# Kernel optimization log

Measured on AMD Instinct MI355X. Metric: run time of the kernel, lower is better.

Reference implementation:

```python
import math
import jax, jax.numpy as jnp
from jax import lax
import numpy as np

D_MODEL = 1024
BATCH = 2
SEQ = 8192
DEPTH = 2

HEAD_DIM = 64
GRID_W = 64
RMS_EPS = 1e-6
NEG = -1e30
A_PATTERNS = ((128, 1), (512, 4), (2048, 16))
A_GROUPS = 3
A_HEADS = 4
A_W = A_GROUPS * A_HEADS * HEAD_DIM
A_OUT = A_HEADS * HEAD_DIM
B_HEADS = 8
B_W = B_HEADS * HEAD_DIM
B_WIN_ROWS = 8
B_WIN_COLS = 16
B_QCOLS = 16
B_KCOLS = 32
C_Q_HEADS = 8
C_KV_HEADS = 2
C_QW = C_Q_HEADS * HEAD_DIM
C_KVW = C_KV_HEADS * HEAD_DIM
C_QBLOCK = 128
ROPE_THETA = 10000.0
ROPE_AXIS_DIM = HEAD_DIM // 2
T5_BUCKETS = 32
T5_MAX_DIST = 1024
N_BRANCH = 3
GATE_W = N_BRANCH * D_MODEL
IN_SIZES = (A_W, A_W, A_W, B_W, B_W, B_W, C_QW, C_KVW, C_KVW, GATE_W)
IN_W = sum(IN_SIZES)
D_FF = math.ceil(8 * D_MODEL / 3 / 256) * 256


def rms_norm(x, g):
    xf = x.astype(jnp.float32)
    y = xf * lax.rsqrt(jnp.mean(xf * xf, axis=-1, keepdims=True) + RMS_EPS)
    return (y * g.astype(jnp.float32)).astype(x.dtype)


def t5_bucket(rel):
    half = T5_BUCKETS // 2
    max_exact = half // 2
    ret = jnp.where(rel > 0, half, 0)
    n = jnp.abs(rel)
    nf = jnp.maximum(n, 1).astype(jnp.float32)
    large = max_exact + (jnp.log(nf / max_exact) / math.log(T5_MAX_DIST / max_exact)
                         * (half - max_exact)).astype(jnp.int32)
    large = jnp.minimum(large, half - 1)
    return ret + jnp.where(n < max_exact, n, large)


def t5_dilated_bias(table_g, window, rate):
    R = window // (2 * rate)
    i = jnp.arange(R)[:, None]
    j = jnp.arange(3 * R)[None, :]
    rel = (j - R - i) * rate
    return jnp.transpose(table_g[t5_bucket(rel)], (2, 0, 1)).astype(jnp.float32)


def dilated_window_attn(q, k, v, bias, window, rate):
    B, S, H, hd = q.shape
    R = window // (2 * rate)
    L = S // rate
    nb = -(-L // R)
    Lp = nb * R

    def to_sub(t):
        t = t.reshape(B, L, rate, H, hd).transpose(0, 2, 1, 3, 4)
        return jnp.pad(t, ((0, 0), (0, 0), (0, Lp - L), (0, 0), (0, 0)))

    def key_blocks(t):
        tp = jnp.pad(to_sub(t), ((0, 0), (0, 0), (R, R), (0, 0), (0, 0)))
        tp = tp.reshape(B, rate, nb + 2, R, H, hd)
        return jnp.concatenate([tp[:, :, :-2], tp[:, :, 1:-1], tp[:, :, 2:]], axis=3)

    qs = to_sub(q).reshape(B, rate, nb, R, H, hd)
    kb, vb = key_blocks(k), key_blocks(v)
    s = jnp.einsum('brnqhd,brnkhd->brnhqk', qs, kb,
                   preferred_element_type=jnp.float32) * (hd ** -0.5) + bias
    i = jnp.arange(R)[:, None]
    j = jnp.arange(3 * R)[None, :]
    in_win = jnp.abs(j - R - i) <= R
    kpos = jnp.arange(nb)[:, None] * R + jnp.arange(3 * R)[None, :] - R
    valid = (kpos >= 0) & (kpos < L)
    mask = in_win[None, :, :] & valid[:, None, :]
    s = jnp.where(mask[:, None], s, NEG)
    m = jnp.max(s, axis=-1, keepdims=True)
    e = jnp.exp(s - m)
    den = jnp.sum(e, axis=-1, keepdims=True)
    p = (e / den).astype(v.dtype)
    lse = (m + jnp.log(den))[..., 0]
    o = jnp.einsum('brnhqk,brnkhd->brnqhd', p, vb)
    o = o.reshape(B, rate, Lp, H, hd)[:, :, :L].transpose(0, 2, 1, 3, 4).reshape(B, S, H, hd)
    lse = lse.transpose(0, 1, 2, 4, 3).reshape(B, rate, Lp, H)[:, :, :L]
    lse = lse.transpose(0, 2, 1, 3).reshape(B, S, H)
    return o, lse


def neighbourhood_attn(q, k, v, rpb):
    B, S, H, hd = q.shape
    rows = S // GRID_W
    kh = min(B_WIN_ROWS, rows)
    qg = q.reshape(B, rows, GRID_W, H, hd)
    kg = k.reshape(B, rows, GRID_W, H, hd)
    vg = v.reshape(B, rows, GRID_W, H, hd)
    n_cb = GRID_W // B_QCOLS
    mb = jnp.arange(n_cb)
    cs = jnp.clip(mb * B_QCOLS - B_WIN_COLS // 2, 0, GRID_W - B_KCOLS)
    kcol = cs[:, None] + jnp.arange(B_KCOLS)[None, :]
    qcol = mb[:, None] * B_QCOLS + jnp.arange(B_QCOLS)[None, :]
    c0 = jnp.clip(qcol - B_WIN_COLS // 2, 0, GRID_W - B_WIN_COLS)
    col_ok = (kcol[:, None, :] >= c0[..., None]) & (kcol[:, None, :] < c0[..., None] + B_WIN_COLS)
    dc_idx = jnp.clip(kcol[:, None, :] - qcol[..., None] + B_WIN_COLS - 1, 0, 2 * B_WIN_COLS - 2)
    scale = hd ** -0.5

    def one_row(i):
        rs = jnp.clip(i - kh // 2, 0, rows - kh)
        kr = lax.dynamic_slice_in_dim(kg, rs, kh, axis=1)[:, :, kcol]
        vr = lax.dynamic_slice_in_dim(vg, rs, kh, axis=1)[:, :, kcol]
        qr = lax.dynamic_index_in_dim(qg, i, axis=1, keepdims=False).reshape(B, n_cb, B_QCOLS, H, hd)
        s = jnp.einsum('bmqhd,bamchd->bhmqac', qr, kr, preferred_element_type=jnp.float32) * scale
        dr_idx = rs + jnp.arange(kh) - i + B_WIN_ROWS - 1
        bias = rpb[:, dr_idx[None, None, :, None], dc_idx[:, :, None, :]]
        s = jnp.where(col_ok[:, :, None, :], s + bias.astype(jnp.float32), NEG)
        p = jax.nn.softmax(s.reshape(B, H, n_cb, B_QCOLS, kh * B_KCOLS), axis=-1)
        p = p.reshape(B, H, n_cb, B_QCOLS, kh, B_KCOLS).astype(v.dtype)
        o = jnp.einsum('bhmqac,bamchd->bmqhd', p, vr)
        return o.reshape(B, GRID_W, H, hd)

    o = lax.map(one_row, jnp.arange(rows))
    return o.transpose(1, 0, 2, 3, 4).reshape(B, S, H, hd)


def axial_rope_tables(S):
    t = jnp.arange(S)
    inv = ROPE_THETA ** (-jnp.arange(0, ROPE_AXIS_DIM, 2, dtype=jnp.float32) / ROPE_AXIS_DIM)
    ang_r = (t // GRID_W).astype(jnp.float32)[:, None] * inv[None, :]
    ang_c = (t % GRID_W).astype(jnp.float32)[:, None] * inv[None, :]
    return jnp.cos(ang_r), jnp.sin(ang_r), jnp.cos(ang_c), jnp.sin(ang_c)


def rotate(x, cos, sin):
    x1, x2 = jnp.split(x, 2, axis=-1)
    c = cos[None, :, None, :]
    s = sin[None, :, None, :]
    return jnp.concatenate([x1 * c - x2 * s, x1 * s + x2 * c], axis=-1)


def apply_axial_rope(x, tabs):
    cos_r, sin_r, cos_c, sin_c = tabs
    xf = x.astype(jnp.float32)
    out = jnp.concatenate([rotate(xf[..., :ROPE_AXIS_DIM], cos_r, sin_r),
                           rotate(xf[..., ROPE_AXIS_DIM:], cos_c, sin_c)], axis=-1)
    return out.astype(x.dtype)


def gqa_blocked(q, k, v):
    B, S, Hq, hd = q.shape
    Hkv = k.shape[2]
    G = Hq // Hkv
    nqb = S // C_QBLOCK
    qb = q.reshape(B, nqb, C_QBLOCK, Hkv, G, hd).transpose(1, 0, 2, 3, 4, 5)
    scale = hd ** -0.5

    def blk(qi):
        s = jnp.einsum('bqkgd,bskd->bkgqs', qi, k, preferred_element_type=jnp.float32) * scale
        p = jax.nn.softmax(s, axis=-1).astype(v.dtype)
        return jnp.einsum('bkgqs,bskd->bqkgd', p, v)

    o = lax.map(blk, qb)
    return o.transpose(1, 0, 2, 3, 4, 5).reshape(B, S, Hq, hd)


def hybrid_layer(x, t5_biases, rope_tabs, g1, w_in, qk_g, rpb, p_a, p_b, p_c, w_o, g2, w_up, w_down):
    B, S, D = x.shape
    h = rms_norm(x, g1)
    z = h @ w_in
    cuts = np.cumsum(IN_SIZES)[:-1].tolist()
    qa, ka, va, qb, kb, vb, qc, kc, vc, zg = jnp.split(z, cuts, axis=-1)
    qa = rms_norm(qa.reshape(B, S, A_GROUPS, A_HEADS, HEAD_DIM), qk_g[0])
    ka = rms_norm(ka.reshape(B, S, A_GROUPS, A_HEADS, HEAD_DIM), qk_g[1])
    va = va.reshape(B, S, A_GROUPS, A_HEADS, HEAD_DIM)
    outs, lses = [], []
    for g, (win, rate) in enumerate(A_PATTERNS):
        o_g, l_g = dilated_window_attn(qa[:, :, g], ka[:, :, g], va[:, :, g], t5_biases[g], win, rate)
        outs.append(o_g)
        lses.append(l_g)
    wts = jax.nn.softmax(jnp.stack(lses, axis=2), axis=2)
    o_a = jnp.sum(wts[..., None].astype(x.dtype) * jnp.stack(outs, axis=2), axis=2).reshape(B, S, A_OUT)
    qb = rms_norm(qb.reshape(B, S, B_HEADS, HEAD_DIM), qk_g[2])
    kb = rms_norm(kb.reshape(B, S, B_HEADS, HEAD_DIM), qk_g[3])
    o_b = neighbourhood_attn(qb, kb, vb.reshape(B, S, B_HEADS, HEAD_DIM), rpb).reshape(B, S, B_W)
    qc = apply_axial_rope(rms_norm(qc.reshape(B, S, C_Q_HEADS, HEAD_DIM), qk_g[4]), rope_tabs)
    kc = apply_axial_rope(rms_norm(kc.reshape(B, S, C_KV_HEADS, HEAD_DIM), qk_g[5]), rope_tabs)
    o_c = gqa_blocked(qc, kc, vc.reshape(B, S, C_KV_HEADS, HEAD_DIM)).reshape(B, S, C_QW)
    gates = jax.nn.sigmoid(zg.reshape(B, S, N_BRANCH, D))
    merged = gates[:, :, 0] * (o_a @ p_a) + gates[:, :, 1] * (o_b @ p_b) + gates[:, :, 2] * (o_c @ p_c)
    x = x + merged @ w_o
    u = rms_norm(x, g2) @ w_up
    a, b = jnp.split(u, 2, axis=-1)
    return x + (jax.nn.silu(a) * b) @ w_down


def setup_inputs(seed: int = 0) -> dict:
    key = jax.random.key(seed)
    ks = jax.random.split(key, 14)
    f32 = jnp.float32
    nrm = lambda k, shape, s: jax.random.normal(k, shape, f32) * s
    return {
        "x": nrm(ks[0], (BATCH, SEQ, D_MODEL), 1.0),
        "rel_bias_table": nrm(ks[1], (T5_BUCKETS, A_GROUPS * A_HEADS), 0.3),
        "norm1": 1.0 + nrm(ks[2], (DEPTH, D_MODEL), 0.05),
        "w_in": nrm(ks[3], (DEPTH, D_MODEL, IN_W), D_MODEL ** -0.5),
        "qk_gain": 1.0 + nrm(ks[4], (DEPTH, 6, HEAD_DIM), 0.05),
        "nat_rpb": nrm(ks[5], (DEPTH, B_HEADS, 2 * B_WIN_ROWS - 1, 2 * B_WIN_COLS - 1), 0.3),
        "w_br_a": nrm(ks[6], (DEPTH, A_OUT, D_MODEL), A_OUT ** -0.5),
        "w_br_b": nrm(ks[7], (DEPTH, B_W, D_MODEL), B_W ** -0.5),
        "w_br_c": nrm(ks[8], (DEPTH, C_QW, D_MODEL), C_QW ** -0.5),
        "w_o": nrm(ks[9], (DEPTH, D_MODEL, D_MODEL), D_MODEL ** -0.5),
        "norm2": 1.0 + nrm(ks[10], (DEPTH, D_MODEL), 0.05),
        "w_up": nrm(ks[11], (DEPTH, D_MODEL, 2 * D_FF), D_MODEL ** -0.5),
        "w_down": nrm(ks[12], (DEPTH, D_FF, D_MODEL), D_FF ** -0.5),
    }


def reference(x, rel_bias_table, norm1, w_in, qk_gain, nat_rpb, w_br_a, w_br_b, w_br_c, w_o,
              norm2, w_up, w_down):
    S = x.shape[1]
    t5_biases = [t5_dilated_bias(rel_bias_table[:, g * A_HEADS:(g + 1) * A_HEADS], win, rate)
                 for g, (win, rate) in enumerate(A_PATTERNS)]
    rope_tabs = axial_rope_tables(S)
    for l in range(DEPTH):
        x = hybrid_layer(x, t5_biases, rope_tabs, norm1[l], w_in[l], qk_gain[l], nat_rpb[l],
                         w_br_a[l], w_br_b[l], w_br_c[l], w_o[l], norm2[l], w_up[l], w_down[l])
    return x
```

## Files before the change

kernel.hip:

```cpp
#include <hip/hip_runtime.h>
#include <hip/hip_bf16.h>
#include <cstdio>
#include <cstdint>

#define LAS __attribute__((address_space(3)))
#define GAS __attribute__((address_space(1)))
typedef unsigned short bf16_t;
typedef short bf16x8 __attribute__((ext_vector_type(8)));
typedef short s16x4 __attribute__((ext_vector_type(4)));
typedef float f32x4 __attribute__((ext_vector_type(4)));
typedef float f32x2 __attribute__((ext_vector_type(2)));
typedef float f32x16 __attribute__((ext_vector_type(16)));
typedef unsigned u32x4 __attribute__((ext_vector_type(4)));
typedef unsigned u32x2 __attribute__((ext_vector_type(2)));

constexpr int BATCH = 2, SEQ = 8192, MTOK = BATCH * SEQ, DM = 1024, DEPTH = 2;
constexpr int ZP = 4608;
constexpr int ZQA = 0, ZKA = 768, ZVA = 1536, ZQB = 2304, ZKB = 2816, ZVB = 3328, ZQC = 3840, ZKC = 4352, ZVC = 4480;
constexpr int ZGATE = 768;
constexpr int INW = 7680, NQKV = 4608, NGATE = 3072;
constexpr int OP = 1280;
constexpr int DFF = 2816;
constexpr float RMS_EPS = 1e-6f;
constexpr float LOG2E = 1.4426950408889634f;
constexpr float C2 = 0.125f * LOG2E;
constexpr float NEGBIG = -1e30f;

constexpr size_t MiB = 1u << 20;
constexpr size_t WS_CTL = 0, CTL_ZERO_BYTES = 64 * 1024;
constexpr size_t WS_SSQ = 1 * MiB;
constexpr size_t WS_WIN = 2 * MiB;
constexpr size_t WS_PCAT = 17 * MiB;
constexpr size_t WS_WO = WS_PCAT + 1024 * 1280 * 2;
constexpr size_t WS_WUP = WS_WO + 2 * MiB;
constexpr size_t WS_WDN = WS_WUP + 11 * MiB;
constexpr size_t WS_XB0 = 38 * MiB;
constexpr size_t WS_BIG = 70 * MiB;
constexpr size_t WS_OBUF = 214 * MiB;
constexpr size_t WS_LSE = 254 * MiB;
constexpr size_t WS_END = 256 * MiB;
static_assert(WS_WDN + (size_t)1024 * 2816 * 2 <= WS_XB0, "weights fit");
// ... 206 lines not shown
        if (more) { PG8_WAIT_V(0); PG8_BAR; PG8_SCHED;
            PG8_STAGE(PG8_SB(1, 0), cB + tk + 3 * kstep, voffB); PG8_STAGE(PG8_SB(1, 1), cB + hstepB + tk + 3 * kstep, voffB); PG8_STAGE(PG8_SA(1, 0), cA + tk + 3 * kstep, voffA);
            PG8_LDB(B0, 0, 0); PG8_LDB(B1, 0, 1); PG8_LDA(At, 0, 0); PG8_SCHED; }
        PG8_MMA(0, 0, Au, C0); PG8_MMA(0, 1, Au, C1);
        PG8_WAIT_L(0);
    }
    if constexpr (Epi::NEEDS_RS) { rs_fill_finish(rsf, (LAS float*)(lds + RSTAB_OFF), 128, tid); PG8_WAIT_L(0); PG8_BAR; }
    int fr_ = fr, fq_ = fq; asm volatile("" : "+v"(fr_), "+v"(fq_));
    (void)E(acc, u, wr, wc, fr_, fq_, lds + STG_OFF + wid * STG_WAVE);
    PG8_WAIT_V(0); PG8_BAR;
#undef PG8_SA
#undef PG8_SB
#undef PG8_STAGE
#undef PG8_LDA
#undef PG8_LDB
#undef PG8_MMA
#undef PG8_WAIT_V
#undef PG8_WAIT_L
#undef PG8_BAR
#undef PG8_SCHED
}
}

__device__ __forceinline__ float shx(float v, int o) {
    int l; asm volatile("v_mbcnt_lo_u32_b32 %0, -1, 0\n\tv_mbcnt_hi_u32_b32 %0, -1, %0" : "=v"(l));
    return __int_as_float(__builtin_amdgcn_ds_bpermute((l ^ o) << 2, __float_as_int(v)));
}

__device__ __forceinline__ float row_rs(const float* ssq, int row, int fq) {
    const f32x4 a = *(const f32x4*)(ssq + (size_t)row * 16 + 4 * fq);
    float s = (a.x + a.y) + (a.z + a.w);
    s += shx(s, 16); s += shx(s, 32);
    return __builtin_amdgcn_rsqf(s * (1.0f / 1024.0f) + RMS_EPS);
}
__device__ __forceinline__ float sum_fq4(float x) {
    { auto r = __builtin_amdgcn_permlane32_swap(__float_as_uint(x), __float_as_uint(x), false, false); x = __uint_as_float(r[0]) + __uint_as_float(r[1]); }
    { auto r = __builtin_amdgcn_permlane16_swap(__float_as_uint(x), __float_as_uint(x), false, false); x = __uint_as_float(r[0]) + __uint_as_float(r[1]); }
    return x;
}
#ifndef WT_STORES
#define WT_STORES 1
#endif
__device__ __forceinline__ void store16_wt(void* p, u32x4 v) {
#if WT_STORES
    asm volatile("global_store_dwordx4 %0, %1, off sc1\n\ts_nop 1" :: "v"(p), "v"(v) : "memory");
#else
// ... 47 lines not shown
#pragma unroll
                        for (int n = 0; n < 2; ++n) { const f32x4 x = v[bj][n]; ss += (x.x * x.x + x.y * x.y) + (x.z * x.z + x.w * x.w); }
                    ss = sum_fq4(ss);
                    const float r = __builtin_amdgcn_rsqf(ss * (1.0f / 64.0f) + RMS_EPS);
#pragma unroll
                    for (int bj = 0; bj < 2; ++bj)
#pragma unroll
                        for (int n = 0; n < 2; ++n) v[bj][n] = v[bj][n] * r * g[bj][n];
                }
                if (kind == 2) {
                    const int t = row & (SEQ - 1); const float pr = (float)(t >> 6), pc = (float)(t & 63);
#pragma unroll
                    for (int bj = 0; bj < 2; ++bj) { const float pos = bj ? pc : pr;
#pragma unroll
                        for (int e = 0; e < 4; ++e) { const float rev = pos * inv[e]; const float c = __builtin_amdgcn_cosf(rev), s = __builtin_amdgcn_sinf(rev);
                            const float x1 = v[bj][0][e], x2 = v[bj][1][e]; v[bj][0][e] = x1 * c - x2 * s; v[bj][1][e] = x1 * s + x2 * c; } }
                }
#pragma unroll
                for (int bj = 0; bj < 2; ++bj)
#pragma unroll
                    for (int n = 0; n < 2; ++n) { const f32x4 x = v[bj][n] * sc; u32x2 w; w.x = cvt_pk_bf16(x.x, x.y); w.y = cvt_pk_bf16(x.z, x.w); *(LAS u32x2*)(stg + fr * STG_ROW + 64 * bj + 32 * n + 8 * fq) = w; }
                { const int lane_ = fq * 16 + fr, r8 = lane_ >> 3, ch = lane_ & 7; const int rowg = row - fr;
                  const u32x4 w0 = *(const LAS u32x4*)(stg + r8 * STG_ROW + 16 * ch), w1 = *(const LAS u32x4*)(stg + (r8 + 8) * STG_ROW + 16 * ch);
                  bf16_t* gp = Z + (size_t)(rowg + r8) * ZP + 256 * pn + 64 * wc + 8 * ch;
                  store16_wt(gp, w0); store16_wt(gp + (size_t)8 * ZP, w1); }
                asm volatile("" ::: "memory");
            }
        return true;
    }
};
struct EpiGate {
    static constexpr int IDEMP = 2; static constexpr bool NEEDS_RS = true;
    bf16_t* G; const float* ssq;
    __device__ __forceinline__ bool operator()(acc_t& acc, const pg8::Unit& u, int wr, int wc, int fr, int fq, LAS unsigned char* stg) const {
        const LAS float* rstab = (const LAS float*)(stg - (wr * 4 + wc) * STG_WAVE + 8 * STG_WAVE) + wr * 64 + fr;
        const int lane_ = fq * 16 + fr, r8 = lane_ >> 3, ch = lane_ & 7;
#pragma unroll
        for (int ai = 0; ai < 2; ++ai)
#pragma unroll
            for (int m = 0; m < 4; ++m) {
                if (ai >= u.nai) continue;
                const int row = u.pm * 256 + u.rowoff + ai * 128 + wr * 64 + m * 16 + fr;
                const float rsn = rstab[ai * 128 + m * 16] * (-LOG2E);
#define GATE_E(v) (1.0f + fast_exp2(fminf((v) * rsn, 60.0f)))
#pragma unroll
                for (int bj = 0; bj < 2; ++bj) { const f32x4 a = acc[ai][bj][m][0], b = acc[ai][bj][m][1]; u32x4 w;
                    w.x = cvt_pk_bf16(GATE_E(a.x), GATE_E(a.y)); w.y = cvt_pk_bf16(GATE_E(a.z), GATE_E(a.w));
                    w.z = cvt_pk_bf16(GATE_E(b.x), GATE_E(b.y)); w.w = cvt_pk_bf16(GATE_E(b.z), GATE_E(b.w));
                    *(LAS u32x4*)(stg + fr * STG_ROW + 64 * bj + 16 * fq) = w; }
#undef GATE_E
                { const u32x4 w0 = *(const LAS u32x4*)(stg + r8 * STG_ROW + 16 * ch), w1 = *(const LAS u32x4*)(stg + (r8 + 8) * STG_ROW + 16 * ch);
                  bf16_t* gp = G + (size_t)(row - fr + r8) * ZP + 256 * u.pn + 64 * wc + 8 * ch;
                  store16_wt(gp, w0); store16_wt(gp + (size_t)8 * ZP, w1); }
                asm volatile("" ::: "memory");
            }
        return true;
    }
};
struct EpiBranch {
    static constexpr int IDEMP = 0; static constexpr bool NEEDS_RS = false;
    const bf16_t* G; bf16_t* Mg;
    __device__ __forceinline__ bool operator()(acc_t& acc, const pg8::Unit& u, int wr, int wc, int fr, int fq, LAS unsigned char* stg) const {
        const int seg = u.seg; const int rowb = u.pm * 256 + wr * 64; const int colw = 256 * u.pn + 64 * wc;
        const int lane_ = fq * 16 + fr, r8 = lane_ >> 3, ch = lane_ & 7;
        u32x4 gbuf[2][4];
#define EBR_ISSUE(k, pp) do { const bf16_t* gp_ = G + (size_t)(rowb + ((k) >> 2) * 128 + ((k) & 3) * 16 + r8) * ZP + seg * 1024 + colw + 8 * ch; \
            gbuf[pp][0] = __builtin_nontemporal_load((const u32x4*)gp_); gbuf[pp][1] = __builtin_nontemporal_load((const u32x4*)(gp_ + (size_t)8 * ZP)); \
            if (seg < 2) { gbuf[pp][2] = __builtin_nontemporal_load((const u32x4*)(gp_ + 1024)); gbuf[pp][3] = __builtin_nontemporal_load((const u32x4*)(gp_ + (size_t)8 * ZP + 1024)); } } while (0)
        EBR_ISSUE(0, 0);
#pragma unroll
        for (int k = 0; k < 8; ++k) {
            if (k + 1 < 8) EBR_ISSUE(k + 1, (k + 1) & 1);
            const int ai = k >> 2, m = k & 3; const int rowg = rowb + ai * 128 + m * 16;
            u32x4 gc[2], gn[2];
            *(LAS u32x4*)(stg + r8 * STG_ROW + 16 * ch) = gbuf[k & 1][0]; *(LAS u32x4*)(stg + (r8 + 8) * STG_ROW + 16 * ch) = gbuf[k & 1][1];
            gc[0] = *(const LAS u32x4*)(stg + fr * STG_ROW + 16 * fq); gc[1] = *(const LAS u32x4*)(stg + fr * STG_ROW + 64 + 16 * fq);
            if (seg < 2) {
                *(LAS u32x4*)(stg + r8 * STG_ROW + 16 * ch) = gbuf[k & 1][2]; *(LAS u32x4*)(stg + (r8 + 8) * STG_ROW + 16 * ch) = gbuf[k & 1][3];
                gn[0] = *(const LAS u32x4*)(stg + fr * STG_ROW + 16 * fq); gn[1] = *(const LAS u32x4*)(stg + fr * STG_ROW + 64 + 16 * fq); }
#pragma unroll
            for (int bj = 0; bj < 2; ++bj) {
                const u32x4 gw = gc[bj];
                float f0 = fast_rcp(bf_lo(gw.x)), f1 = fast_rcp(bf_hi(gw.x)), f2 = fast_rcp(bf_lo(gw.y)), f3 = fast_rcp(bf_hi(gw.y)), f4 = fast_rcp(bf_lo(gw.z)), f5 = fast_rcp(bf_hi(gw.z)), f6 = fast_rcp(bf_lo(gw.w)), f7 = fast_rcp(bf_hi(gw.w));
                if (seg < 2) { const u32x4 nw = gn[bj];
                    f0 *= bf_lo(nw.x); f1 *= bf_hi(nw.x); f2 *= bf_lo(nw.y); f3 *= bf_hi(nw.y);
                    f4 *= bf_lo(nw.z); f5 *= bf_hi(nw.z); f6 *= bf_lo(nw.w); f7 *= bf_hi(nw.w); }
                f32x4 a = acc[ai][bj][m][0], b = acc[ai][bj][m][1];
                a.x *= f0; a.y *= f1; a.z *= f2; a.w *= f3; b.x *= f4; b.y *= f5; b.z *= f6; b.w *= f7;
                if (seg < 2) { acc[ai][bj][m][0] = a; acc[ai][bj][m][1] = b; }
                else { u32x4 w; w.x = cvt_pk_bf16(a.x, a.y); w.y = cvt_pk_bf16(a.z, a.w); w.z = cvt_pk_bf16(b.x, b.y); w.w = cvt_pk_bf16(b.z, b.w);
                    *(LAS u32x4*)(stg + fr * STG_ROW + 64 * bj + 16 * fq) = w; } }
// ... 331 lines not shown
#pragma unroll
      for (int r = 0; r < 16; ++r) { const int orow = crow(r, hi);
#pragma unroll
        for (int d0 = 0; d0 < 2; ++d0) { const float v = o[d0][r] * rli[r]; stg[orow * 64 + d0 * 32 + r32] = (bf16_t)(cvt_pk_bf16(v, v) & 0xffffu); } }
      asm volatile("s_waitcnt lgkmcnt(0)" ::: "memory");
      bf16_t* Ob = O + (size_t)(b * SEQ) * OP + 256 + 64 * h;
#pragma unroll
      for (int i = 0; i < 4; ++i) { const int row = i * 8 + (lane >> 3), ch = lane & 7; const u32x4 v = *(const LAS u32x4*)(stg + row * 64 + ch * 8);
          *(u32x4*)(Ob + (size_t)((i0 + 2 * p + (row >> 4)) * 64 + 16 * mb + (row & 15)) * OP + ch * 8) = v; } }
    ATT_LBAR();
#undef B2_STAGE
}
__device__ __forceinline__ void unit_b8(const bf16_t* Z, bf16_t* O, const LAS float* tab, int b, int h, int i0, const float Bref, LAS char* shm) {
    int tid = threadIdx.x; asm volatile("" : "+v"(tid));
    const int lane = tid & 63, r32 = lane & 31, hi = lane >> 5; const int wid = __builtin_amdgcn_readfirstlane(tid >> 6);
    const int p = wid >> 2, mb = wid & 3; int cs = 16 * mb - 8; cs = cs < 0 ? 0 : (cs > 32 ? 32 : cs);
    int R0 = i0 - 4; R0 = R0 < 0 ? 0 : (R0 > 120 ? 120 : R0); int rsl = i0 + 3; rsl = rsl < 0 ? 0 : (rsl > 120 ? 120 : rsl);
    const int NS = (rsl + 8 - R0 + 1) >> 1, NR = 2 * NS;
    const unsigned lds0 = (unsigned)(uintptr_t)shm;
    LAS float* wsf = (LAS float*)(shm + B2_WS) + wid * 64;
    const unsigned kdst = lds0 + B2_K + wid * 1024, vdst = lds0 + B2_V + wid * 1024;
    const int vbl = (int)(lds0 + B2_V) + cs * 64 + ((lane >> 4) & 1) * 32 + (lane & 3) * 8 + (4 * hi + ((lane & 15) >> 2)) * 64;
    const lds_cptr kpl = (lds_cptr)shm + B2_K + hi * 1024 + (cs + r32) * 16;
    const bf16_t* Zb = Z + (size_t)(b * SEQ) * ZP + 64 * h;
#define B8_STAGE(ri) do { int kr_ = R0 + (ri); kr_ = kr_ > 127 ? 127 : kr_; const int sl_ = (ri) & (B2_NSLOT - 1); \
        const bf16_t* kp_ = Zb + (size_t)(kr_ * 64 + lane) * ZP + ZKB + wid * 8; const bf16_t* vp_ = Zb + (size_t)(kr_ * 64 + 16 * (wid & 3) + (lane >> 2)) * ZP + ZVB + (wid >> 2) * 32 + (lane & 3) * 8; \
        glds16(kp_, (unsigned)__builtin_amdgcn_readfirstlane(kdst + sl_ * SLOTB)); glds16(vp_, (unsigned)__builtin_amdgcn_readfirstlane(vdst + sl_ * SLOTB)); } while (0)
    const int qcol = 16 * mb + (r32 & 15), qrowA = i0 + 2 * p + (r32 >> 4), qrowB = qrowA + 4;
    bf16x8 qa[4], qb[4];
    { const bf16_t* qp = Zb + (size_t)(qrowA * 64 + qcol) * ZP + ZQB; const bf16_t* qq = Zb + (size_t)(qrowB * 64 + qcol) * ZP + ZQB;
#pragma unroll
      for (int d0 = 0; d0 < 4; ++d0) { qa[d0] = *(const bf16x8*)(qp + d0 * 16 + hi * 8); qb[d0] = *(const bf16x8*)(qq + d0 * 16 + hi * 8); } }
    asm volatile("" ::: "memory");
#pragma unroll
    for (int ri = 0; ri < 4; ++ri) B8_STAGE(ri);
    float mrun = Bref, lrA = 0.f, lrB = 0.f; f32x16 oa[2], ob[2]; oa[0] = f32x16{}; oa[1] = f32x16{}; ob[0] = f32x16{}; ob[1] = f32x16{}; bool first = false;
    f32x16 cm0, cm1 = f32x16{};
    { int c0w = qcol - 8; c0w = c0w < 0 ? 0 : (c0w > 48 ? 48 : c0w);
#pragma unroll
      for (int r = 0; r < 16; ++r) { const int kc = cs + crow(r, hi); cm0[r] = (kc >= c0w && kc < c0w + 16) ? -Bref : NEGBIG; } }
    const PolB2 PA{tab, i0, R0}, PB{tab, i0 + 4, R0};
    int a0 = i0 + 2 * p - 4; a0 = a0 < 0 ? 0 : (a0 > 120 ? 120 : a0); int a1 = i0 + 2 * p - 3; a1 = a1 < 0 ? 0 : (a1 > 120 ? 120 : a1);
    int b0 = i0 + 2 * p;     b0 = b0 < 0 ? 0 : (b0 > 120 ? 120 : b0); int b1 = i0 + 2 * p + 1; b1 = b1 < 0 ? 0 : (b1 > 120 ? 120 : b1);
#define B8_STEP(PP, QQ, LR, OO) do { __builtin_amdgcn_sched_barrier(0); \
        if (mb == 0)      att_step<0x0FFFu, 0x0FFFu, true>(PP, s, wid, cm0, cm1, kbA, kbB, vbA, vbB, QQ, mrun, LR, OO, wsf, first, r32, hi); \
        else if (mb == 3) att_step<0xFFF0u, 0xFFF0u, true>(PP, s, wid, cm0, cm1, kbA, kbB, vbA, vbB, QQ, mrun, LR, OO, wsf, first, r32, hi); \
        else              att_step<0xFFFFu, 0xFFFFu, true>(PP, s, wid, cm0, cm1, kbA, kbB, vbA, vbB, QQ, mrun, LR, OO, wsf, first, r32, hi); \
        __builtin_amdgcn_sched_barrier(0); } while (0)
#pragma unroll 1
    for (int s = 0; s < NS; ++s) {
        if (s == 0) { ATT_WAIT_BAR(4); } else { ATT_WAIT_BAR(0); }
        if (s >= 1 && 2 * s + 2 < NR) { B8_STAGE(2 * s + 2); B8_STAGE(2 * s + 3); }
        const int krA = R0 + 2 * s;
// ... 7 lines not shown
    LAS bf16_t* stg = (LAS bf16_t*)(shm + B2_OST) + wid * 2048;
#define B8_OUT(LR, OO, ROW0) do { float l_ = LR; \
        { auto rr = __builtin_amdgcn_permlane32_swap(__float_as_uint(l_), __float_as_uint(l_), false, false); l_ = __uint_as_float(rr[0]) + __uint_as_float(rr[1]); } \
        if (hi == 0) wsf[32 + r32] = l_; \
        asm volatile("s_waitcnt lgkmcnt(0)" ::: "memory"); \
        _Pragma("unroll") for (int r = 0; r < 16; ++r) { const int orow = crow(r, hi); const float rl_ = fast_rcp(wsf[32 + orow]); \
            _Pragma("unroll") for (int d0 = 0; d0 < 2; ++d0) { const float v = OO[d0][r] * rl_; stg[orow * 64 + d0 * 32 + r32] = (bf16_t)(cvt_pk_bf16(v, v) & 0xffffu); } } \
        asm volatile("s_waitcnt lgkmcnt(0)" ::: "memory"); \
        _Pragma("unroll") for (int i = 0; i < 4; ++i) { const int row = i * 8 + (lane >> 3), ch = lane & 7; const u32x4 v = *(const LAS u32x4*)(stg + row * 64 + ch * 8); \
            *(u32x4*)(Ob + (size_t)(((ROW0) + (row >> 4)) * 64 + 16 * mb + (row & 15)) * OP + ch * 8) = v; } \
        asm volatile("s_waitcnt lgkmcnt(0)" ::: "memory"); } while (0)
    B8_OUT(lrA, oa, i0 + 2 * p);
    B8_OUT(lrB, ob, i0 + 4 + 2 * p);
    ATT_LBAR();
#undef B8_STAGE
#undef B8_STEP
#undef B8_OUT
}
struct PolA {
    static constexpr int KIND = 2;
    bf16_t* Z; float* LSE; const LAS float* tab; int b, g, h, rate, rho, u, nblk; bool dry;
    __device__ __forceinline__ int ntiles() const { return 6; }
    __device__ __forceinline__ size_t tokrow(int didx) const { return (size_t)(b * SEQ + didx * rate + rho); }
    __device__ __forceinline__ const bf16_t* qrow(int wid, int r32) const { return Z + tokrow(256 * u + 32 * wid + r32) * ZP + ZQA + 256 * g + 64 * h; }
    __device__ __forceinline__ int blk(int j) const { int bj = 4 * u - 1 + j; return bj < 0 ? 0 : (bj >= nblk ? nblk - 1 : bj); }
    __device__ __forceinline__ const bf16_t* kptr(int j, int row) const { return Z + tokrow(64 * blk(j) + row) * ZP + ZKA + 256 * g + 64 * h; }
    __device__ __forceinline__ const bf16_t* vptr(int j, int row) const { return Z + tokrow(64 * blk(j) + row) * ZP + ZVA + 256 * g + 64 * h; }
    __device__ __forceinline__ bool active(int j, int wid) const { const int bj = 4 * u - 1 + j, d = bj - (4 * u + (wid >> 1)); return bj >= 0 && bj < nblk && d >= -1 && d <= 1; }
    __device__ __forceinline__ void prep(f32x16&, f32x16&, int, int, int) const {}
    template <unsigned L0, unsigned L1> __device__ __forceinline__ void cinit(f32x16& c0, f32x16& c1, const f32x16&, const f32x16&, float mhat, int j, int wid, int r32, int hi) const {
        const int qi = 256 * u + 32 * wid + r32; const LAS float* base = tab + (64 * (4 * u - 1 + j) - qi + 4 * hi + 127);
#pragma unroll
        for (int r = 0; r < 16; ++r) { const int kc = (r & 3) + 8 * (r >> 2); c0[r] = L0 ? base[kc] - mhat : 0.f; c1[r] = L1 ? base[kc + 32] - mhat : 0.f; }
    }
    __device__ __forceinline__ bool skip_out() const { return dry; }
    __device__ __forceinline__ int pattern(int j, int wid) const { const int d = (4 * u - 1 + j) - (4 * u + (wid >> 1)); return (d < 0 && (wid & 1)) ? 3 : ((d > 0 && !(wid & 1)) ? 4 : 0); }
    __device__ __forceinline__ void store_lse(int wid, int r32, int hi, float m, float l) const {
        if (hi == 0) LSE[tokrow(256 * u + 32 * wid + r32) * 12 + g * 4 + h] = (m + __builtin_amdgcn_logf(l)) * 0.6931471805599453f;
    }
    __device__ __forceinline__ bf16_t* optr(int wid, int row) const { return Z + tokrow(256 * u + 32 * wid + row) * ZP + ZQA + 256 * g + 64 * h; }
};
__device__ __forceinline__ int t5_bucket(int rel) {
    const int ret = rel > 0 ? 16 : 0; const int n = rel < 0 ? -rel : rel;
    const float nf = (float)(n < 1 ? 1 : n);
    int large = 8 + (int)(__logf(nf / 8.0f) / 4.852030263919617f * 8.0f);
    large = large > 15 ? 15 : large;
    return ret + (n < 8 ? n : large);
}
}

namespace attp {
using bf16=__hip_bfloat16;
__device__ __forceinline__ int crow(int r,int hi){return (r&3)+8*(r>>2)+4*hi;}
#define SBAR() __builtin_amdgcn_sched_barrier(0)
constexpr int NSLOT=3, SLOTB=8192;
constexpr int NW=8, QBLK=32, KVBLK=64; constexpr int LDS_K=0, LDS_V=NSLOT*SLOTB, LDS_WS=2*NSLOT*SLOTB, LDS_OST=LDS_WS+NW*64*4, LDS_BYTES=LDS_OST+NW*4096;
__device__ __forceinline__ void glds16(const void*gsrc,unsigned lds_dst){unsigned keep;
  asm volatile("s_mov_b32 %0, m0\n\ts_mov_b32 m0, %2\n\ts_nop 0\n\tglobal_load_lds_dwordx4 %1, off\n\ts_mov_b32 m0, %0":"=&s"(keep):"v"(gsrc),"s"(lds_dst):"memory");}
__device__ __forceinline__ float max3f(float a,float b,float c){float r;asm("v_max3_f32 %0, %1, %2, %3":"=v"(r):"v"(a),"v"(b),"v"(c));return r;}
__device__ __forceinline__ float max2f(float a,float b){float r;asm("v_max_f32_e32 %0, %1, %2":"=v"(r):"v"(a),"v"(b));return r;}
__device__ __forceinline__ float fadd_s(float a,float b){float r;asm("v_add_f32_e32 %0, %1, %2":"=v"(r):"v"(a),"v"(b));return r;}
__device__ __forceinline__ float fsub_s(float a,float b){float r;asm("v_sub_f32_e32 %0, %1, %2":"=v"(r):"v"(a),"v"(b));return r;}
typedef float f32x2_t __attribute__((ext_vector_type(2)));
// ... 292 lines not shown
    constexpr int NITEMS = I_IN + I_PA + 2 * I_PB + I_O + I_UP + I_DN;
    for (int it = gw; it < NITEMS; it += NGW) {
        int r = it;
        if (r < I_IN) { p0_transpose_item(w_in, INW, n1, (bf16_t*)(ws + WS_WIN), DM, 0, 0, scr, r, lane); continue; } r -= I_IN;
        if (r < I_PA) { p0_transpose_item(pa, DM, nullptr, (bf16_t*)(ws + WS_PCAT), OP, 0, 1, scr, r, lane); continue; } r -= I_PA;
        if (r < I_PB) { p0_transpose_item(pb, DM, nullptr, (bf16_t*)(ws + WS_PCAT), OP, 256, 1, scr, r, lane); continue; } r -= I_PB;
        if (r < I_PB) { p0_transpose_item(pc, DM, nullptr, (bf16_t*)(ws + WS_PCAT), OP, 768, 1, scr, r, lane); continue; } r -= I_PB;
        if (r < I_O) { p0_transpose_item(w_o, DM, nullptr, (bf16_t*)(ws + WS_WO), DM, 0, 4, scr, r, lane); continue; } r -= I_O;
        if (r < I_UP) { p0_transpose_item(w_up, 2 * DFF, n2, (bf16_t*)(ws + WS_WUP), DM, 0, 3, scr, r, lane); continue; } r -= I_UP;
        p0_transpose_item(w_dn, DM, nullptr, (bf16_t*)(ws + WS_WDN), DFF, 0, 4, scr, r, lane);
    }
}

struct MergeA {
    const bf16_t* Z; bf16_t* OB; const float* LSE; int gw, NGW, lane;
    __device__ __forceinline__ void operator()() const {
#pragma unroll 1
        for (int t2 = 4 * gw; t2 < MTOK / 2; t2 += 4 * NGW) {
            u32x4 a[4], b[4], c[4]; float l0[4], l1[4], l2[4];
            const int q = lane & 31, h = q >> 3;
#pragma unroll
            for (int k = 0; k < 4; ++k) { const int tok = 2 * (t2 + k) + (lane >> 5);
                const float* ls = LSE + (size_t)tok * 12 + h; l0[k] = ls[0]; l1[k] = ls[4]; l2[k] = ls[8];
                const bf16_t* zr = Z + (size_t)tok * ZP + ZQA + 8 * q; a[k] = __builtin_nontemporal_load((const u32x4*)zr); b[k] = __builtin_nontemporal_load((const u32x4*)(zr + 256)); c[k] = __builtin_nontemporal_load((const u32x4*)(zr + 512)); }
#pragma unroll
            for (int k = 0; k < 4; ++k) { const int tok = 2 * (t2 + k) + (lane >> 5);
                const float mx = fmaxf(l0[k], fmaxf(l1[k], l2[k])); float w0 = fast_exp2((l0[k] - mx) * LOG2E), w1 = fast_exp2((l1[k] - mx) * LOG2E), w2 = fast_exp2((l2[k] - mx) * LOG2E);
                const float inv = fast_rcp(w0 + w1 + w2); w0 *= inv; w1 *= inv; w2 *= inv;
                u32x4 o;
                o.x = cvt_pk_bf16(w0 * bf_lo(a[k].x) + w1 * bf_lo(b[k].x) + w2 * bf_lo(c[k].x), w0 * bf_hi(a[k].x) + w1 * bf_hi(b[k].x) + w2 * bf_hi(c[k].x));
                o.y = cvt_pk_bf16(w0 * bf_lo(a[k].y) + w1 * bf_lo(b[k].y) + w2 * bf_lo(c[k].y), w0 * bf_hi(a[k].y) + w1 * bf_hi(b[k].y) + w2 * bf_hi(c[k].y));
                o.z = cvt_pk_bf16(w0 * bf_lo(a[k].z) + w1 * bf_lo(b[k].z) + w2 * bf_lo(c[k].z), w0 * bf_hi(a[k].z) + w1 * bf_hi(b[k].z) + w2 * bf_hi(c[k].z));
                o.w = cvt_pk_bf16(w0 * bf_lo(a[k].w) + w1 * bf_lo(b[k].w) + w2 * bf_lo(c[k].w), w0 * bf_hi(a[k].w) + w1 * bf_hi(b[k].w) + w2 * bf_hi(c[k].w));
                *(u32x4*)(OB + (size_t)tok * OP + 8 * q) = o; }
        }
    }
};
__device__ __forceinline__ float block_max8(float v, LAS float* scr, int tid) {
#pragma unroll
    for (int o = 1; o < 64; o <<= 1) v = fmaxf(v, shx(v, o));
    if ((tid & 63) == 0) scr[tid >> 6] = v;
    __syncthreads();
    float r = scr[0];
#pragma unroll
    for (int i = 1; i < 8; ++i) r = fmaxf(r, scr[i]);
    __syncthreads();
    return r;
// ... 97 lines not shown
        }
        SEAM(pb + 1);
        if (PHON(2) && IN(pb + 2)) {
            PHASE_LOCALS();
            bf16_t* Z = (bf16_t*)(ws + WS_BIG); bf16_t* OB = (bf16_t*)(ws + WS_OBUF); float* LSE = (float*)(ws + WS_LSE);
            LAS char* shm = (LAS char*)lds;
            float BrefA, BrefB, BrefC;
            LAS float* mxscr = (LAS float*)(shm + att::LDS_TAB + 4096);
            { const float* gq = args.in[4] + l * 6 * 64;
              if (tid < 64) { float v[6];
#pragma unroll
                  for (int t = 0; t < 6; ++t) v[t] = fabsf(gq[t * 64 + tid]);
#pragma unroll
                  for (int o = 1; o < 64; o <<= 1)
#pragma unroll
                      for (int t = 0; t < 6; ++t) v[t] = fmaxf(v[t], shx(v[t], o));
                  if (tid == 0) {
#pragma unroll
                      for (int t = 0; t < 6; ++t) mxscr[8 + t] = v[t]; } }
              __syncthreads();
              BrefA = 64.0f * mxscr[8] * mxscr[9] * C2 * 1.02f; BrefB = 64.0f * mxscr[10] * mxscr[11] * C2 * 1.02f; BrefC = 64.0f * mxscr[12] * mxscr[13] * C2 * 1.02f; }
#pragma unroll 1
            for (int i = 0; i < 2 * TIME_C * ATT_DO_C; ++i) { const int id = vcu * 2 + (i & 1); const int bh = id >> 5; const int b = bh >> 3, h = bh & 7, qb = id & 31;
                const bf16_t* Qw = Z + (size_t)(b * SEQ + qb * 256 + wave * 32) * ZP + ZQC + 64 * h;
                const bf16_t* Kh = Z + (size_t)(b * SEQ) * ZP + ZKC + 64 * (h >> 2); const bf16_t* Vh = Z + (size_t)(b * SEQ) * ZP + ZVC + 64 * (h >> 2);
                bf16_t* Ow = OB + (size_t)(b * SEQ + qb * 256 + wave * 32) * OP + 768 + 64 * h;
                attp::attn_unit<8, ZP, OP, true>((const attp::bf16*)Qw, (const attp::bf16*)Kh, (const attp::bf16*)Vh, (attp::bf16*)Ow, SEQ / 64, BrefC, shm); }
            LAS float* tab = (LAS float*)(shm + att::LDS_TAB);
            const float* rpb = args.in[5] + (size_t)l * 8 * 15 * 31;
            for (int rep = 0; rep < TIME_B * ATT_DO_B; ++rep) { const int idb = vcu;
                const int hB = (idb >> 4) & 7;
                LAS float* tabB = (LAS float*)(shm + att::B2_TAB);
                float bmx = 0.f;
                for (int e = tid; e < 16 * 128; e += 512) { const int dr = e >> 7, dc = (e & 127) - 48; const float tv = dr == 15 ? NEGBIG : ((dc >= 0 && dc <= 30) ? rpb[hB * 465 + dr * 31 + dc] * LOG2E : 0.f); tabB[e] = tv; if (dr != 15) bmx = fmaxf(bmx, tv); }
                const float BrefBu = BrefB + block_max8(bmx, mxscr, tid);
                att::unit_b8(Z, OB, tabB, (idb >> 7) & 1, hB, 8 * (idb & 15), BrefBu, shm); }
            const float* rbt = args.in[1];
            { const float bv = (tid < 32 * 12) ? fabsf(rbt[tid]) * LOG2E : 0.f; BrefA += block_max8(bv, mxscr, tid); }
#define MK_POLA(ii, PA) const int ida_##PA = vcu * 3 + ((ii) % 3); const int bgh_##PA = ida_##PA >> 5, sub_##PA = ida_##PA & 31; const int g_##PA = (bgh_##PA % 12) >> 2; \
            const int rate_##PA = g_##PA == 0 ? 1 : (g_##PA == 1 ? 4 : 16); const int rho_##PA = g_##PA == 0 ? 0 : (g_##PA == 1 ? (sub_##PA >> 3) : (sub_##PA >> 1)); const int u_##PA = g_##PA == 0 ? sub_##PA : (g_##PA == 1 ? (sub_##PA & 7) : (sub_##PA & 1)); \
            const att::PolA PA{Z, LSE, tab, bgh_##PA / 12, g_##PA, bgh_##PA & 3, rate_##PA, rho_##PA, u_##PA, (SEQ / rate_##PA) / 64, (ii) >= 3}
            int tab_gh = -1;
#pragma unroll 1
            for (int i = 3 * (TIME_A - 1); i >= 0 && i < 3 * TIME_A * ATT_DO_A; i = (i == 5 ? 0 : (i == 2 ? 99 : i + 1))) { MK_POLA(i, Pc); MK_POLA((i % 3) + 1 < 3 ? i + 1 : i, Pn);
                if (Pc.g * 4 + Pc.h != tab_gh) { tab_gh = Pc.g * 4 + Pc.h;
                    if (tid < 255) { const int d = tid - 127; tab[tid] = (d >= -64 && d <= 64) ? rbt[att::t5_bucket(d * Pc.rate) * 12 + Pc.g * 4 + Pc.h] * LOG2E : NEGBIG; } }
                att::unit_simple<att::PolA>(Pc, (i % 3) > 0, Pn, (i % 3) + 1 < 3, BrefA, shm); }
#undef MK_POLA
        }
        SEAM(pb + 2);
        if (PHON(3) && IN(pb + 3)) {
            PHASE_LOCALS();
            const MergeA mrg{(const bf16_t*)(ws + WS_BIG), (bf16_t*)(ws + WS_OBUF), (const float*)(ws + WS_LSE), gw, NGW, lane};
            const pg8::Order<1> S = pg8::make_order<1>((l == 0) ? (const bf16_t*)(ws + WS_XB0) : (const bf16_t*)args.out, DM, (const bf16_t*)(ws + WS_WIN) + (size_t)NQKV * DM, DM, MTOK, NGATE, DM, G, bx);
            EpiGate E{(bf16_t*)(ws + WS_BIG) + ZGATE, (const float*)(ws + WS_SSQ)};
            for (int rep = 0; rep < TIME_G1B; ++rep) pg8::gemm_phase(lds, S, DM, DM, E, nullptr, nullptr, mrg);
        }
        SEAM(pb + 3);
        if (PHON(4) && IN(pb + 4)) {
            PHASE_LOCALS();
            const pg8::Order<3> S = pg8::make_order<3>((const bf16_t*)(ws + WS_OBUF), OP, (const bf16_t*)(ws + WS_PCAT), OP, MTOK, DM, 256, G, bx);
            EpiBranch E{(const bf16_t*)(ws + WS_BIG) + ZGATE, (bf16_t*)(ws + WS_XB0)};
            for (int rep = 0; rep < TIME_G2; ++rep) pg8::gemm_phase(lds, S, OP, OP, E);
        }
        SEAM(pb + 4);
        if (PHON(5) && IN(pb + 5)) {
            PHASE_LOCALS();
            const pg8::Order<1> S = pg8::make_order<1>((const bf16_t*)(ws + WS_XB0), DM, (const bf16_t*)(ws + WS_WO), DM, MTOK, DM, DM, G, bx);
            if (l == 0) { EpiRes<true, false> E{(const void*)args.in[0], nullptr, (bf16_t*)(ws + WS_OBUF), (float*)(ws + WS_SSQ)}; pg8::gemm_phase(lds, S, DM, DM, E); }
            else { EpiRes<false, false> E{(const void*)args.out, nullptr, (bf16_t*)(ws + WS_OBUF), (float*)(ws + WS_SSQ)}; pg8::gemm_phase(lds, S, DM, DM, E); }
        }
        SEAM(pb + 5);
        if (PHON(6) && IN(pb + 6)) {
            PHASE_LOCALS();
            const pg8::Order<1> S = pg8::make_order<1>((const bf16_t*)(ws + WS_OBUF), DM, (const bf16_t*)(ws + WS_WUP), DM, MTOK, 2 * DFF, DM, G, bx);
            EpiSwiglu E{(bf16_t*)(ws + WS_BIG), (const float*)(ws + WS_SSQ)};
            for (int rep = 0; rep < TIME_G4; ++rep) {
                const int fullr = S.nwg / G, tailn = S.nwg - fullr * G;
                if (2 * tailn == G) { pg8::Order<1> S2 = S; S2.maxr = fullr;
                    pg8::Unit tu; S.tile_of(fullr * G + (bx % tailn), tu);
                    pg8::gemm_phase(lds, S2, DM, DM, E, S.A + (size_t)tu.pm * S.tstepA + (size_t)(bx / tailn) * 128 * DM * 2, S.Bt + (size_t)tu.pn * S.tstepB);
                    pg8::gemm_half_phase(lds, S, fullr * G + (bx % tailn), bx / tailn, DM, DM, E, true); }
                else pg8::gemm_phase(lds, S, DM, DM, E); }
        }
        SEAM(pb + 6);
// ... 40 lines not shown
```

Baseline: 1.807 ms.

## Store Z projections as per-head planes with dilation-permuted token order

The QKV projection epilogue now writes each 64-wide head slice into its own contiguous plane (stride 64) instead of rows of width 4608. For the dilated attention groups, tokens are permuted so that each dilation phase is contiguous. The gate outputs move to a separate region with pitch 3072. This is meant to make the attention K/V/Q loads dense and coalesced, especially the strided dilated gathers, at the cost of scattered stores in the epilogue and permuted reads in the merge step.

```diff
diff --git a/kernel.hip b/kernel.hip
--- a/kernel.hip
+++ b/kernel.hip
@@ -17,6 +17,9 @@
 constexpr int BATCH = 2, SEQ = 8192, MTOK = BATCH * SEQ, DM = 1024, DEPTH = 2;
 constexpr int ZP = 4608;
 constexpr int ZQA = 0, ZKA = 768, ZVA = 1536, ZQB = 2304, ZKB = 2816, ZVB = 3328, ZQC = 3840, ZKC = 4352, ZVC = 4480;
+constexpr int ZSL = 64;
+constexpr size_t ZGOFF = (size_t)12 * 16384 * 64;
+constexpr int ZGP = 3072;
 constexpr int ZGATE = 768;
 constexpr int INW = 7680, NQKV = 4608, NGATE = 3072;
 constexpr int OP = 1280;
@@ -269,6 +272,8 @@
 }
 }
 
+__device__ __forceinline__ int zperm(int tok, int lr) { return (tok & ~(SEQ - 1)) + ((tok & ((1 << lr) - 1)) << (13 - lr)) + ((tok & (SEQ - 1)) >> lr); }
+__device__ __forceinline__ size_t zplane(int slot) { return (size_t)slot * MTOK * ZSL; }
 __device__ __forceinline__ float shx(float v, int o) {
     int l; asm volatile("v_mbcnt_lo_u32_b32 %0, -1, 0\n\tv_mbcnt_hi_u32_b32 %0, -1, %0" : "=v"(l));
     return __int_as_float(__builtin_amdgcn_ds_bpermute((l ^ o) << 2, __float_as_int(v)));
@@ -362,8 +367,9 @@
                     for (int n = 0; n < 2; ++n) { const f32x4 x = v[bj][n] * sc; u32x2 w; w.x = cvt_pk_bf16(x.x, x.y); w.y = cvt_pk_bf16(x.z, x.w); *(LAS u32x2*)(stg + fr * STG_ROW + 64 * bj + 32 * n + 8 * fq) = w; }
                 { const int lane_ = fq * 16 + fr, r8 = lane_ >> 3, ch = lane_ & 7; const int rowg = row - fr;
                   const u32x4 w0 = *(const LAS u32x4*)(stg + r8 * STG_ROW + 16 * ch), w1 = *(const LAS u32x4*)(stg + (r8 + 8) * STG_ROW + 16 * ch);
-                  bf16_t* gp = Z + (size_t)(rowg + r8) * ZP + 256 * pn + 64 * wc + 8 * ch;
-                  store16_wt(gp, w0); store16_wt(gp + (size_t)8 * ZP, w1); }
+                  const int lr_ = (pn < 9) ? 2 * (pn % 3) : 0;
+                  bf16_t* zp_ = Z + zplane(4 * pn + wc) + 8 * ch;
+                  store16_wt(zp_ + (size_t)zperm(rowg + r8, lr_) * ZSL, w0); store16_wt(zp_ + (size_t)zperm(rowg + r8 + 8, lr_) * ZSL, w1); }
                 asm volatile("" ::: "memory");
             }
         return true;
@@ -390,8 +396,8 @@
                     *(LAS u32x4*)(stg + fr * STG_ROW + 64 * bj + 16 * fq) = w; }
 #undef GATE_E
                 { const u32x4 w0 = *(const LAS u32x4*)(stg + r8 * STG_ROW + 16 * ch), w1 = *(const LAS u32x4*)(stg + (r8 + 8) * STG_ROW + 16 * ch);
-                  bf16_t* gp = G + (size_t)(row - fr + r8) * ZP + 256 * u.pn + 64 * wc + 8 * ch;
-                  store16_wt(gp, w0); store16_wt(gp + (size_t)8 * ZP, w1); }
+                  bf16_t* gp = G + (size_t)(row - fr + r8) * ZGP + 256 * u.pn + 64 * wc + 8 * ch;
+                  store16_wt(gp, w0); store16_wt(gp + (size_t)8 * ZGP, w1); }
                 asm volatile("" ::: "memory");
             }
         return true;
@@ -404,9 +410,9 @@
         const int seg = u.seg; const int rowb = u.pm * 256 + wr * 64; const int colw = 256 * u.pn + 64 * wc;
         const int lane_ = fq * 16 + fr, r8 = lane_ >> 3, ch = lane_ & 7;
         u32x4 gbuf[2][4];
-#define EBR_ISSUE(k, pp) do { const bf16_t* gp_ = G + (size_t)(rowb + ((k) >> 2) * 128 + ((k) & 3) * 16 + r8) * ZP + seg * 1024 + colw + 8 * ch; \
-            gbuf[pp][0] = __builtin_nontemporal_load((const u32x4*)gp_); gbuf[pp][1] = __builtin_nontemporal_load((const u32x4*)(gp_ + (size_t)8 * ZP)); \
-            if (seg < 2) { gbuf[pp][2] = __builtin_nontemporal_load((const u32x4*)(gp_ + 1024)); gbuf[pp][3] = __builtin_nontemporal_load((const u32x4*)(gp_ + (size_t)8 * ZP + 1024)); } } while (0)
+#define EBR_ISSUE(k, pp) do { const bf16_t* gp_ = G + (size_t)(rowb + ((k) >> 2) * 128 + ((k) & 3) * 16 + r8) * ZGP + seg * 1024 + colw + 8 * ch; \
+            gbuf[pp][0] = __builtin_nontemporal_load((const u32x4*)gp_); gbuf[pp][1] = __builtin_nontemporal_load((const u32x4*)(gp_ + (size_t)8 * ZGP)); \
+            if (seg < 2) { gbuf[pp][2] = __builtin_nontemporal_load((const u32x4*)(gp_ + 1024)); gbuf[pp][3] = __builtin_nontemporal_load((const u32x4*)(gp_ + (size_t)8 * ZGP + 1024)); } } while (0)
         EBR_ISSUE(0, 0);
 #pragma unroll
         for (int k = 0; k < 8; ++k) {
@@ -784,13 +790,13 @@
     const unsigned kdst = lds0 + B2_K + wid * 1024, vdst = lds0 + B2_V + wid * 1024;
     const int vbl = (int)(lds0 + B2_V) + cs * 64 + ((lane >> 4) & 1) * 32 + (lane & 3) * 8 + (4 * hi + ((lane & 15) >> 2)) * 64;
     const lds_cptr kpl = (lds_cptr)shm + B2_K + hi * 1024 + (cs + r32) * 16;
-    const bf16_t* Zb = Z + (size_t)(b * SEQ) * ZP + 64 * h;
+    const bf16_t* ZbQ = Z + zplane(36 + h) + (size_t)(b * SEQ) * ZSL; const bf16_t* ZbK = Z + zplane(44 + h) + (size_t)(b * SEQ) * ZSL; const bf16_t* ZbV = Z + zplane(52 + h) + (size_t)(b * SEQ) * ZSL;
 #define B8_STAGE(ri) do { int kr_ = R0 + (ri); kr_ = kr_ > 127 ? 127 : kr_; const int sl_ = (ri) & (B2_NSLOT - 1); \
-        const bf16_t* kp_ = Zb + (size_t)(kr_ * 64 + lane) * ZP + ZKB + wid * 8; const bf16_t* vp_ = Zb + (size_t)(kr_ * 64 + 16 * (wid & 3) + (lane >> 2)) * ZP + ZVB + (wid >> 2) * 32 + (lane & 3) * 8; \
+        const bf16_t* kp_ = ZbK + (size_t)(kr_ * 64 + lane) * ZSL + wid * 8; const bf16_t* vp_ = ZbV + (size_t)(kr_ * 64 + 16 * (wid & 3) + (lane >> 2)) * ZSL + (wid >> 2) * 32 + (lane & 3) * 8; \
         glds16(kp_, (unsigned)__builtin_amdgcn_readfirstlane(kdst + sl_ * SLOTB)); glds16(vp_, (unsigned)__builtin_amdgcn_readfirstlane(vdst + sl_ * SLOTB)); } while (0)
     const int qcol = 16 * mb + (r32 & 15), qrowA = i0 + 2 * p + (r32 >> 4), qrowB = qrowA + 4;
     bf16x8 qa[4], qb[4];
-    { const bf16_t* qp = Zb + (size_t)(qrowA * 64 + qcol) * ZP + ZQB; const bf16_t* qq = Zb + (size_t)(qrowB * 64 + qcol) * ZP + ZQB;
+    { const bf16_t* qp = ZbQ + (size_t)(qrowA * 64 + qcol) * ZSL; const bf16_t* qq = ZbQ + (size_t)(qrowB * 64 + qcol) * ZSL;
 #pragma unroll
       for (int d0 = 0; d0 < 4; ++d0) { qa[d0] = *(const bf16x8*)(qp + d0 * 16 + hi * 8); qb[d0] = *(const bf16x8*)(qq + d0 * 16 + hi * 8); } }
     asm volatile("" ::: "memory");
@@ -844,10 +850,11 @@
     bf16_t* Z; float* LSE; const LAS float* tab; int b, g, h, rate, rho, u, nblk; bool dry;
     __device__ __forceinline__ int ntiles() const { return 6; }
     __device__ __forceinline__ size_t tokrow(int didx) const { return (size_t)(b * SEQ + didx * rate + rho); }
-    __device__ __forceinline__ const bf16_t* qrow(int wid, int r32) const { return Z + tokrow(256 * u + 32 * wid + r32) * ZP + ZQA + 256 * g + 64 * h; }
+    __device__ __forceinline__ size_t zrow(int didx) const { return (size_t)(b * SEQ + rho * (SEQ / rate) + didx); }
+    __device__ __forceinline__ const bf16_t* qrow(int wid, int r32) const { return Z + zplane(4 * g + h) + zrow(256 * u + 32 * wid + r32) * ZSL; }
     __device__ __forceinline__ int blk(int j) const { int bj = 4 * u - 1 + j; return bj < 0 ? 0 : (bj >= nblk ? nblk - 1 : bj); }
-    __device__ __forceinline__ const bf16_t* kptr(int j, int row) const { return Z + tokrow(64 * blk(j) + row) * ZP + ZKA + 256 * g + 64 * h; }
-    __device__ __forceinline__ const bf16_t* vptr(int j, int row) const { return Z + tokrow(64 * blk(j) + row) * ZP + ZVA + 256 * g + 64 * h; }
+    __device__ __forceinline__ const bf16_t* kptr(int j, int row) const { return Z + zplane(12 + 4 * g + h) + zrow(64 * blk(j) + row) * ZSL; }
+    __device__ __forceinline__ const bf16_t* vptr(int j, int row) const { return Z + zplane(24 + 4 * g + h) + zrow(64 * blk(j) + row) * ZSL; }
     __device__ __forceinline__ bool active(int j, int wid) const { const int bj = 4 * u - 1 + j, d = bj - (4 * u + (wid >> 1)); return bj >= 0 && bj < nblk && d >= -1 && d <= 1; }
     __device__ __forceinline__ void prep(f32x16&, f32x16&, int, int, int) const {}
     template <unsigned L0, unsigned L1> __device__ __forceinline__ void cinit(f32x16& c0, f32x16& c1, const f32x16&, const f32x16&, float mhat, int j, int wid, int r32, int hi) const {
@@ -860,7 +867,7 @@
     __device__ __forceinline__ void store_lse(int wid, int r32, int hi, float m, float l) const {
         if (hi == 0) LSE[tokrow(256 * u + 32 * wid + r32) * 12 + g * 4 + h] = (m + __builtin_amdgcn_logf(l)) * 0.6931471805599453f;
     }
-    __device__ __forceinline__ bf16_t* optr(int wid, int row) const { return Z + tokrow(256 * u + 32 * wid + row) * ZP + ZQA + 256 * g + 64 * h; }
+    __device__ __forceinline__ bf16_t* optr(int wid, int row) const { return Z + zplane(4 * g + h) + zrow(256 * u + 32 * wid + row) * ZSL; }
 };
 __device__ __forceinline__ int t5_bucket(int rel) {
     const int ret = rel > 0 ? 16 : 0; const int n = rel < 0 ? -rel : rel;
@@ -1199,7 +1206,10 @@
 #pragma unroll
             for (int k = 0; k < 4; ++k) { const int tok = 2 * (t2 + k) + (lane >> 5);
                 const float* ls = LSE + (size_t)tok * 12 + h; l0[k] = ls[0]; l1[k] = ls[4]; l2[k] = ls[8];
-                const bf16_t* zr = Z + (size_t)tok * ZP + ZQA + 8 * q; a[k] = __builtin_nontemporal_load((const u32x4*)zr); b[k] = __builtin_nontemporal_load((const u32x4*)(zr + 256)); c[k] = __builtin_nontemporal_load((const u32x4*)(zr + 512)); }
+                const int dq = 8 * (q & 7);
+                a[k] = __builtin_nontemporal_load((const u32x4*)(Z + zplane(h) + (size_t)tok * ZSL + dq));
+                b[k] = __builtin_nontemporal_load((const u32x4*)(Z + zplane(4 + h) + (size_t)zperm(tok, 2) * ZSL + dq));
+                c[k] = __builtin_nontemporal_load((const u32x4*)(Z + zplane(8 + h) + (size_t)zperm(tok, 4) * ZSL + dq)); }
 #pragma unroll
             for (int k = 0; k < 4; ++k) { const int tok = 2 * (t2 + k) + (lane >> 5);
                 const float mx = fmaxf(l0[k], fmaxf(l1[k], l2[k])); float w0 = fast_exp2((l0[k] - mx) * LOG2E), w1 = fast_exp2((l1[k] - mx) * LOG2E), w2 = fast_exp2((l2[k] - mx) * LOG2E);
@@ -1343,10 +1353,10 @@
               BrefA = 64.0f * mxscr[8] * mxscr[9] * C2 * 1.02f; BrefB = 64.0f * mxscr[10] * mxscr[11] * C2 * 1.02f; BrefC = 64.0f * mxscr[12] * mxscr[13] * C2 * 1.02f; }
 #pragma unroll 1
             for (int i = 0; i < 2 * TIME_C * ATT_DO_C; ++i) { const int id = vcu * 2 + (i & 1); const int bh = id >> 5; const int b = bh >> 3, h = bh & 7, qb = id & 31;
-                const bf16_t* Qw = Z + (size_t)(b * SEQ + qb * 256 + wave * 32) * ZP + ZQC + 64 * h;
-                const bf16_t* Kh = Z + (size_t)(b * SEQ) * ZP + ZKC + 64 * (h >> 2); const bf16_t* Vh = Z + (size_t)(b * SEQ) * ZP + ZVC + 64 * (h >> 2);
+                const bf16_t* Qw = Z + zplane(60 + h) + (size_t)(b * SEQ + qb * 256 + wave * 32) * ZSL;
+                const bf16_t* Kh = Z + zplane(68 + (h >> 2)) + (size_t)(b * SEQ) * ZSL; const bf16_t* Vh = Z + zplane(70 + (h >> 2)) + (size_t)(b * SEQ) * ZSL;
                 bf16_t* Ow = OB + (size_t)(b * SEQ + qb * 256 + wave * 32) * OP + 768 + 64 * h;
-                attp::attn_unit<8, ZP, OP, true>((const attp::bf16*)Qw, (const attp::bf16*)Kh, (const attp::bf16*)Vh, (attp::bf16*)Ow, SEQ / 64, BrefC, shm); }
+                attp::attn_unit<8, ZSL, OP, true>((const attp::bf16*)Qw, (const attp::bf16*)Kh, (const attp::bf16*)Vh, (attp::bf16*)Ow, SEQ / 64, BrefC, shm); }
             LAS float* tab = (LAS float*)(shm + att::LDS_TAB);
             const float* rpb = args.in[5] + (size_t)l * 8 * 15 * 31;
             for (int rep = 0; rep < TIME_B * ATT_DO_B; ++rep) { const int idb = vcu;
@@ -1374,14 +1384,14 @@
             PHASE_LOCALS();
             const MergeA mrg{(const bf16_t*)(ws + WS_BIG), (bf16_t*)(ws + WS_OBUF), (const float*)(ws + WS_LSE), gw, NGW, lane};
             const pg8::Order<1> S = pg8::make_order<1>((l == 0) ? (const bf16_t*)(ws + WS_XB0) : (const bf16_t*)args.out, DM, (const bf16_t*)(ws + WS_WIN) + (size_t)NQKV * DM, DM, MTOK, NGATE, DM, G, bx);
-            EpiGate E{(bf16_t*)(ws + WS_BIG) + ZGATE, (const float*)(ws + WS_SSQ)};
+            EpiGate E{(bf16_t*)(ws + WS_BIG) + ZGOFF, (const float*)(ws + WS_SSQ)};
             for (int rep = 0; rep < TIME_G1B; ++rep) pg8::gemm_phase(lds, S, DM, DM, E, nullptr, nullptr, mrg);
         }
         SEAM(pb + 3);
         if (PHON(4) && IN(pb + 4)) {
             PHASE_LOCALS();
             const pg8::Order<3> S = pg8::make_order<3>((const bf16_t*)(ws + WS_OBUF), OP, (const bf16_t*)(ws + WS_PCAT), OP, MTOK, DM, 256, G, bx);
-            EpiBranch E{(const bf16_t*)(ws + WS_BIG) + ZGATE, (bf16_t*)(ws + WS_XB0)};
+            EpiBranch E{(const bf16_t*)(ws + WS_BIG) + ZGOFF, (bf16_t*)(ws + WS_XB0)};
             for (int rep = 0; rep < TIME_G2; ++rep) pg8::gemm_phase(lds, S, OP, OP, E);
         }
         SEAM(pb + 4);
```

Measured after the change: 1.796 ms. About the same (-0.6%).
